# Kernel optimization log

Hardware: AMD Instinct MI355X
Metric: run time of the kernel (lower is better)

## Reference

```python
import math
import jax, jax.numpy as jnp
from jax import lax
import numpy as np

D_MODEL = 1024
BATCH = 32
SEQ = 256
DEPTH = 2
DEC_BATCH = 8
DEC_SEQ = 4096

GRID_W = 64
POS_BASE = 10000.0
N_DIR = 2
N_HEADS = 4
HEAD_DK = D_MODEL // (2 * N_HEADS)
HEAD_DV = D_MODEL // N_HEADS
DK = N_HEADS * HEAD_DK
DV = N_HEADS * HEAD_DV
GATE_RANK = 16
GATE_TAU = 16.0
CHUNK = 64
S5_WIDTH = D_MODEL // 2
S5_GROUP = 16
S5_GROUPS = S5_WIDTH // S5_GROUP
S5_STATE = 64
D_FF = 4 * D_MODEL
N_MOD = 6
EPS = 1e-6
SPLITS = (DK, DK, DV, DV, N_DIR * GATE_RANK, S5_WIDTH, D_MODEL, D_MODEL)
SPLIT_IDX = tuple(int(i) for i in np.cumsum(SPLITS)[:-1])
D_IN = int(sum(SPLITS))


def rms_norm(x, g):
    x32 = x.astype(jnp.float32)
    y = x32 * lax.rsqrt(jnp.mean(jnp.square(x32), -1, keepdims=True) + EPS) * g.astype(jnp.float32)
    return y.astype(x.dtype)


def grid_pos_embed(n_tokens, dim):
    rows = n_tokens // GRID_W
    r = jnp.repeat(jnp.arange(rows, dtype=jnp.float32), GRID_W)
    col = jnp.tile(jnp.arange(GRID_W, dtype=jnp.float32), rows)
    quarter = dim // 4
    omega = 1.0 / (POS_BASE ** (jnp.arange(quarter, dtype=jnp.float32) / quarter))
    ar = r[:, None] * omega
    ac = col[:, None] * omega
    return jnp.concatenate([jnp.sin(ar), jnp.cos(ar), jnp.sin(ac), jnp.cos(ac)], axis=-1)


def gla_scan(q, k, v, log_a, s0):
    B, T, H, _ = q.shape
    dv = v.shape[-1]
    n = T // CHUNK

    def blocks(a):
        return a.reshape(B, n, CHUNK, H, a.shape[-1]).transpose(1, 0, 3, 2, 4)

    qb, kb, vb, gb = blocks(q), blocks(k), blocks(v), blocks(log_a)
    cum = jnp.cumsum(gb, axis=3)
    total = cum[:, :, :, -1:, :]
    q_dec = qb * jnp.exp(cum)
    k_in = kb * jnp.exp(-cum)
    k_out = kb * jnp.exp(total - cum)
    mask = jnp.tril(jnp.ones((CHUNK, CHUNK), dtype=bool))
    scores = jnp.where(mask, jnp.einsum('nbhid,nbhjd->nbhij', q_dec, k_in), 0.0)
    o_intra = jnp.einsum('nbhij,nbhjv->nbhiv', scores, vb)

    def step(s, inp):
        qd, ko, vv, tot = inp
        o = jnp.einsum('bhid,bhdv->bhiv', qd, s)
        s = jnp.exp(tot[:, :, 0, :])[..., None] * s + jnp.einsum('bhjd,bhjv->bhdv', ko, vv)
        return s, o

    s_final, o_inter = lax.scan(step, s0, (q_dec, k_out, vb, total))
    o = (o_intra + o_inter).transpose(1, 0, 3, 2, 4).reshape(B, T, H, dv)
    return o, s_final


def gla_mixer(q, k, v, r, glr, w_gate_up, b_gate, norm_g, s0):
    B, T, _ = q.shape
    dtype = q.dtype
    f32 = jnp.float32
    qh = q.astype(f32).reshape(B, T, N_HEADS, HEAD_DK) * (HEAD_DK ** -0.5)
    kh = k.astype(f32).reshape(B, T, N_HEADS, HEAD_DK)
    vh = v.astype(f32).reshape(B, T, N_HEADS, HEAD_DV)
    z = jnp.einsum('btnr,nrk->btnk', glr.astype(f32).reshape(B, T, N_DIR, GATE_RANK),
                   w_gate_up.astype(f32)) + b_gate.astype(f32)
    log_a = (jax.nn.log_sigmoid(z) / GATE_TAU).reshape(B, T, N_DIR, N_HEADS, HEAD_DK)
    s0 = s0.astype(f32)
    o_f, s_f = gla_scan(qh, kh, vh, log_a[:, :, 0], s0[:, 0])
    flip = lambda a: jnp.flip(a, axis=1)
    o_b, s_b = gla_scan(flip(qh), flip(kh), flip(vh), flip(log_a[:, :, 1]), s0[:, 1])
    o = o_f + flip(o_b)
    o = o * lax.rsqrt(jnp.mean(jnp.square(o), -1, keepdims=True) + EPS) * norm_g.astype(f32)
    o = o.reshape(B, T, DV) * jax.nn.silu(r.astype(f32))
    return o.astype(dtype), jnp.stack([s_f, s_b], axis=1)


def _linear_recurrence(earlier, later):
    a_e, b_e = earlier
    a_l, b_l = later
    return a_l * a_e, a_l * b_e + b_l


def s5_direction(u, lam_re, lam_im, log_step, b_re, b_im, c_re, c_im, s0_re, s0_im):
    T = u.shape[1]
    lam = lax.complex(lam_re, lam_im)
    lam_bar = jnp.exp(lam * jnp.exp(log_step)[:, None])
    b_bar = ((lam_bar - 1.0) / lam)[..., None] * lax.complex(b_re, b_im)
    bu = jnp.einsum('btgn,gpn->tbgp', u.astype(jnp.complex64), b_bar)
    bu = bu.at[0].add(lam_bar * lax.complex(s0_re, s0_im))
    a = jnp.broadcast_to(lam_bar, (T, 1) + lam_bar.shape)
    _, s = lax.associative_scan(_linear_recurrence, (a, bu), axis=0)
    y = jnp.einsum('tbgp,gnp->btgn', s, lax.complex(c_re, c_im)).real
    return y, s[-1].real, s[-1].imag


def s5_mixer(u, s5_params, d, w_glu, b_glu, s0_re, s0_im):
    B, T, _ = u.shape
    f32 = jnp.float32
    u32 = u.astype(f32)
    ug = u32.reshape(B, T, S5_GROUPS, S5_GROUP)
    prm = [p_.astype(f32) for p_ in s5_params]
    s0_re = s0_re.astype(f32)
    s0_im = s0_im.astype(f32)
    y_f, f_re, f_im = s5_direction(ug, *[p_[0] for p_ in prm], s0_re[:, 0], s0_im[:, 0])
    y_b, b_re, b_im = s5_direction(jnp.flip(ug, 1), *[p_[1] for p_ in prm], s0_re[:, 1], s0_im[:, 1])
    y = (y_f + jnp.flip(y_b, 1)).reshape(B, T, S5_WIDTH) + d.astype(f32) * u32
    y = jax.nn.gelu(y)
    y = y * jax.nn.sigmoid(y @ w_glu.astype(f32) + b_glu.astype(f32))
    return y.astype(u.dtype), jnp.stack([f_re, b_re], axis=1), jnp.stack([f_im, b_im], axis=1)


def trunk_layer(x, mod, gla_s0, s5_s0_re, s5_s0_im, p):
    shift1, scale1, gate1, shift2, scale2, gate2 = jnp.split(mod[:, None, :], N_MOD, axis=-1)
    h = rms_norm(x, p["norm1_g"]) * (1 + scale1) + shift1
    q, k, v, r, glr, u, ga, gb = jnp.split(h @ p["w_in"], SPLIT_IDX, axis=-1)
    o_gla, gla_state = gla_mixer(q, k, v, r, glr, p["w_gate_up"], p["b_gate"], p["gla_norm_g"], gla_s0)
    o_s5, s5_re, s5_im = s5_mixer(u, p["s5"], p["s5_d"], p["w_glu"], p["b_glu"], s5_s0_re, s5_s0_im)
    merged = (jax.nn.sigmoid(ga) * (o_gla @ p["w_proj_gla"])
              + jax.nn.sigmoid(gb) * (o_s5 @ p["w_proj_s5"]))
    x = x + gate1 * (merged @ p["w_out"])
    h2 = rms_norm(x, p["norm2_g"]) * (1 + scale2) + shift2
    x = x + gate2 * (jnp.square(jax.nn.relu(h2 @ p["w_ff1"])) @ p["w_ff2"])
    return x, gla_state, s5_re, s5_im


def setup_inputs(seed: int = 0) -> dict:
    key = jax.random.key(seed)
    ks = iter(jax.random.split(key, 40))
    f32 = jnp.float32

    def nrm(shape, scale):
        return scale * jax.random.normal(next(ks), shape, f32)

    n_idx = jnp.arange(S5_STATE, dtype=f32)
    s5_shape = (DEPTH, N_DIR, S5_GROUPS, S5_STATE)
    return {
        "x_prompt": nrm((BATCH, SEQ, D_MODEL), 1.0),
        "x_sample": nrm((DEC_BATCH, DEC_SEQ, D_MODEL), 1.0),
        "c": nrm((DEC_BATCH, D_MODEL), 1.0),
        "cache_gla_state": nrm((DEC_BATCH, DEPTH, N_DIR, N_HEADS, HEAD_DK, HEAD_DV), 1.0),
        "state_s5_re": nrm((DEC_BATCH, DEPTH, N_DIR, S5_GROUPS, S5_STATE), 0.5),
        "state_s5_im": nrm((DEC_BATCH, DEPTH, N_DIR, S5_GROUPS, S5_STATE), 0.5),
        "c_ctx": nrm((D_MODEL,), 1.0),
        "w_mod": nrm((DEPTH, D_MODEL, N_MOD * D_MODEL), 0.5 * D_MODEL ** -0.5),
        "b_mod": nrm((DEPTH, N_MOD * D_MODEL), 0.02),
        "norm1_g": 1.0 + nrm((DEPTH, D_MODEL), 0.02),
        "w_in": nrm((DEPTH, D_MODEL, D_IN), D_MODEL ** -0.5),
        "w_gate_up": nrm((DEPTH, N_DIR, GATE_RANK, DK), GATE_RANK ** -0.5),
        "b_gate": nrm((DEPTH, N_DIR, DK), 0.1),
        "gla_norm_g": 1.0 + nrm((DEPTH, HEAD_DV), 0.02),
        "w_proj_gla": nrm((DEPTH, DV, D_MODEL), DV ** -0.5),
        "s5_lam_re": -0.5 + nrm(s5_shape, 0.01),
        "s5_lam_im": math.pi * n_idx + nrm(s5_shape, 0.01),
        "s5_log_step": jax.random.uniform(next(ks), (DEPTH, N_DIR, S5_GROUPS), f32,
                                          math.log(1e-3), math.log(1e-1)),
        "s5_b_re": nrm((DEPTH, N_DIR, S5_GROUPS, S5_STATE, S5_GROUP), (2 * S5_GROUP) ** -0.5),
        "s5_b_im": nrm((DEPTH, N_DIR, S5_GROUPS, S5_STATE, S5_GROUP), (2 * S5_GROUP) ** -0.5),
        "s5_c_re": nrm((DEPTH, N_DIR, S5_GROUPS, S5_GROUP, S5_STATE), S5_STATE ** -0.5),
        "s5_c_im": nrm((DEPTH, N_DIR, S5_GROUPS, S5_GROUP, S5_STATE), S5_STATE ** -0.5),
        "s5_d": nrm((DEPTH, S5_WIDTH), 0.5),
        "w_glu": nrm((DEPTH, S5_WIDTH, S5_WIDTH), S5_WIDTH ** -0.5),
        "b_glu": nrm((DEPTH, S5_WIDTH), 0.02),
        "w_proj_s5": nrm((DEPTH, S5_WIDTH, D_MODEL), S5_WIDTH ** -0.5),
        "w_out": nrm((DEPTH, D_MODEL, D_MODEL), D_MODEL ** -0.5),
        "norm2_g": 1.0 + nrm((DEPTH, D_MODEL), 0.02),
        "w_ff1": nrm((DEPTH, D_MODEL, D_FF), D_MODEL ** -0.5),
        "w_ff2": nrm((DEPTH, D_FF, D_MODEL), D_FF ** -0.5),
        "final_g": 1.0 + nrm((D_MODEL,), 0.02),
    }


def reference(x_prompt, x_sample, c, cache_gla_state, state_s5_re, state_s5_im, c_ctx,
              w_mod, b_mod, norm1_g, w_in, w_gate_up, b_gate, gla_norm_g, w_proj_gla,
              s5_lam_re, s5_lam_im, s5_log_step, s5_b_re, s5_b_im, s5_c_re, s5_c_im, s5_d,
              w_glu, b_glu, w_proj_s5, w_out, norm2_g, w_ff1, w_ff2, final_g):
    layers = [dict(norm1_g=norm1_g[l], w_in=w_in[l], w_gate_up=w_gate_up[l], b_gate=b_gate[l],
                   gla_norm_g=gla_norm_g[l], w_proj_gla=w_proj_gla[l],
                   s5=(s5_lam_re[l], s5_lam_im[l], s5_log_step[l], s5_b_re[l], s5_b_im[l],
                       s5_c_re[l], s5_c_im[l]),
                   s5_d=s5_d[l], w_glu=w_glu[l], b_glu=b_glu[l], w_proj_s5=w_proj_s5[l],
                   w_out=w_out[l], norm2_g=norm2_g[l], w_ff1=w_ff1[l], w_ff2=w_ff2[l])
              for l in range(DEPTH)]

    nb = x_prompt.shape[0]
    gla0 = jnp.zeros((nb, N_DIR, N_HEADS, HEAD_DK, HEAD_DV), jnp.float32)
    s50 = jnp.zeros((nb, N_DIR, S5_GROUPS, S5_STATE), jnp.float32)
    xc = x_prompt
    gla_list, s5_re_list, s5_im_list = [], [], []
    for l in range(DEPTH):
        mod_ctx = (jax.nn.silu(c_ctx) @ w_mod[l] + b_mod[l])[None]
        xc, g_st, s_re, s_im = trunk_layer(xc, mod_ctx, gla0, s50, s50, layers[l])
        gla_list.append(g_st)
        s5_re_list.append(s_re)
        s5_im_list.append(s_im)
    y_prompt = rms_norm(xc, final_g)
    new_gla_state = jnp.stack(gla_list, axis=1)
    new_s5_re = jnp.stack(s5_re_list, axis=1)
    new_s5_im = jnp.stack(s5_im_list, axis=1)

    xs = x_sample + grid_pos_embed(x_sample.shape[1], D_MODEL).astype(x_sample.dtype)
    for l in range(DEPTH):
        mod = jax.nn.silu(c) @ w_mod[l] + b_mod[l]
        xs, _, _, _ = trunk_layer(xs, mod, cache_gla_state[:, l], state_s5_re[:, l],
                                  state_s5_im[:, l], layers[l])
    y_sample = rms_norm(xs, final_g)

    return (y_prompt, y_sample, new_gla_state, new_s5_re, new_s5_im)
```

## Files before the change

### kernel.hip

```cpp
#include <hip/hip_runtime.h>
#include <hip/hip_cooperative_groups.h>
#include <cstdio>
namespace cg = cooperative_groups;

#ifndef MULTI_LAUNCH
#define MULTI_LAUNCH 0
#endif

#ifndef REP_MASK
#define REP_MASK 0
#endif
#ifndef PHASE_SEL
#define PHASE_SEL -1
#endif
#define EN(q) (PHASE_SEL < 0 || PHASE_SEL == (q))
#define LAS __attribute__((address_space(3)))
typedef unsigned short bf16_t;
typedef short bf16x8 __attribute__((ext_vector_type(8)));
typedef float f32x4 __attribute__((ext_vector_type(4)));
typedef unsigned u32x4 __attribute__((ext_vector_type(4)));
typedef unsigned u32x2 __attribute__((ext_vector_type(2)));

constexpr int NTHR = 512;
constexpr int TOK = 40960, TOKP = 8192;
// ... 22 lines not shown
constexpr size_t WS_R5 = 290 * MiB;
constexpr size_t WS_E = 350 * MiB;
constexpr size_t WS_R6 = 390 * MiB;
constexpr size_t WS_R1 = 430 * MiB;
constexpr size_t WS_EMAT = 454 * MiB;
constexpr size_t WS_HID = 130 * MiB;
constexpr size_t WS_END = 510 * MiB;

struct P { const float* in[31]; float* out; unsigned char* ws; int ph_lo, ph_hi; };

__device__ __forceinline__ int tid_() { int t = threadIdx.x; asm volatile("" : "+v"(t)); return t; }
__device__ __forceinline__ int bid_() { int b = blockIdx.x; asm volatile("" : "+s"(b)); return b; }
__device__ __forceinline__ int lnd(int k) { asm volatile("" : "+s"(k)); return k; }
__device__ __forceinline__ unsigned pk_bf16(float lo, float hi) { unsigned r; asm("v_cvt_pk_bf16_f32 %0, %1, %2" : "=v"(r) : "v"(lo), "v"(hi)); return r; }
__device__ __forceinline__ float bf2f(bf16_t b) { return __uint_as_float(((unsigned)b) << 16); }
__device__ __forceinline__ float bflo(unsigned w) { return __uint_as_float(w << 16); }
__device__ __forceinline__ float bfhi(unsigned w) { return __uint_as_float(w & 0xffff0000u); }
__device__ __forceinline__ bf16_t f2bf(float f) { return (bf16_t)(pk_bf16(f, 0.f) & 0xffffu); }
__device__ __forceinline__ float sigmoidf_(float x) { return 1.0f / (1.0f + __expf(-x)); }
__device__ __forceinline__ void store4bf(bf16_t* ptr, f32x4 v) { u32x2 w; w.x = pk_bf16(v[0], v[1]); w.y = pk_bf16(v[2], v[3]); *(u32x2*)ptr = w; }
__device__ __forceinline__ f32x4 load4bf(const bf16_t* ptr) { u32x2 w = *(const u32x2*)ptr; return (f32x4){bflo(w.x), bfhi(w.x), bflo(w.y), bfhi(w.y)}; }
__device__ __forceinline__ int mod_index(int tok) { return tok < TOKP ? 0 : (tok >> 12) - 1; }
__device__ __forceinline__ float wave_sum(float v) {
#pragma unroll
    for (int o = 32; o >= 1; o >>= 1) v += __shfl_xor(v, o);
    return v;
}

namespace pg8 {
constexpr int BM = 256, BK = 64, HALF = 128, HTB = HALF * BK * 2, STAGE_BYTES = 8 * HTB, NXCD = 8, WGM = 8;
__device__ __forceinline__ int lds_byte(int r, int c) { const int st = (r >> 4) * 2 + (c >> 5), rr = r & 15, cc = c & 31, ob = rr * 64 + cc * 2; return st * 1024 + (ob ^ (((ob >> 9) & 1) << 5)); }
__device__ __forceinline__ void stage_rc(int b, int& R, int& C) { const int st = b / 1024, sb = b % 1024, swz = sb ^ (((sb >> 9) & 1) << 5); R = (st >> 1) * 16 + swz / 64; C = (st & 1) * 32 + (swz % 64) / 2; }

struct Unit { int pm, pn, z; };
struct Gemm { const bf16_t* A; const bf16_t* Bt; int M, N, K, lda; size_t sA, sB; int nz; };
struct Order {
    int nM, nN, nwg, G, c, nz;
    __device__ void init(int M, int N, int nz_, int G_, int c_) { nM = M / BM; nN = N / BM; nwg = nM * nN; G = G_; c = c_; nz = nz_; }
    __device__ bool next(int i, Unit& u) const {
        const long L = (long)i * G + c; if (L >= (long)nwg * nz) return false;
        if (nz == 1) {
            int wgid = (int)L; { const int q = nwg / NXCD, r = nwg % NXCD, xcd = wgid % NXCD, off = wgid / NXCD; wgid = (xcd < r ? xcd * (q + 1) : r * (q + 1) + (xcd - r) * q) + off; }
            const int nig = WGM * nN, gid = wgid / nig, fm = gid * WGM, gsz = (nM - fm) < WGM ? (nM - fm) : WGM;
            u.pm = fm + ((wgid % nig) % gsz); u.pn = (wgid % nig) / gsz; u.z = 0;
        } else {
            const int z = (int)(L / nwg), r = (int)(L % nwg); u.z = z; u.pm = r % nM; u.pn = r / nM;
        }
        return true;
    }
};

template <class Epi>
__device__ __forceinline__ void gemm_phase(LAS unsigned char* lds, const Gemm g, const Order& S, const Epi& E) {
    const int tid = tid_(), wid = __builtin_amdgcn_readfirstlane(tid >> 6), lane = tid & 63, wr = wid >> 2, wc = wid & 3, fr = lane & 15, fq = lane >> 4;
    const int K = g.K, nt = K / BK;
    unsigned voffA[2], voffB[2];
#pragma unroll
    for (int i = 0; i < 2; ++i) { int R, C; stage_rc(tid * 16 + i * 8192, R, C); voffA[i] = (unsigned)(R * g.lda + C) * 2u; voffB[i] = (unsigned)(R * K + C) * 2u; }
    const size_t kstep = (size_t)(BK * 2);
    const size_t hstepA = (size_t)HALF * g.lda * 2, hstepB = (size_t)HALF * K * 2;
    const unsigned ldsw = (unsigned)wid * 1024u;
    const int aoff = lds_byte(wr * 64 + fr, fq * 8), boff = lds_byte(wc * 32 + fr, fq * 8);
#define PG8_SA(b, h) (((b) * 2 + (h)) * HTB)
#define PG8_SB(b, h) ((4 + (b) * 2 + (h)) * HTB)
#define PG8_STAGE(bufoff, gbase, voff) do { _Pragma("unroll") for (int _i = 0; _i < 2; ++_i) \
        __builtin_amdgcn_global_load_lds((const unsigned*)((const char*)(gbase) + (voff)[_i]), (LAS unsigned*)(lds + (bufoff) + ldsw + _i * 8192), 16, 0, 0); } while (0)
#define PG8_LDA(dst, b, h) do { _Pragma("unroll") for (int m = 0; m < 4; ++m) _Pragma("unroll") for (int k = 0; k < 2; ++k) dst[m][k] = *(const LAS bf16x8*)(lds + PG8_SA(b, h) + aoff + m * 2048 + k * 1024); } while (0)
#define PG8_LDB(dst, b, h) do { _Pragma("unroll") for (int n = 0; n < 2; ++n) _Pragma("unroll") for (int k = 0; k < 2; ++k) dst[n][k] = *(const LAS bf16x8*)(lds + PG8_SB(b, h) + boff + n * 2048 + k * 1024); } while (0)
#define PG8_MMA(ai, bj, At, Bt) do { __builtin_amdgcn_s_setprio(1); _Pragma("unroll") for (int m = 0; m < 4; ++m) _Pragma("unroll") for (int n = 0; n < 2; ++n) _Pragma("unroll") for (int k = 0; k < 2; ++k) \
        acc[ai][bj][m][n] = __builtin_amdgcn_mfma_f32_16x16x32_bf16(Bt[n][k], At[m][k], acc[ai][bj][m][n], 0, 0, 0); __builtin_amdgcn_s_setprio(0); } while (0)
#define PG8_WAIT_V(n) asm volatile("s_waitcnt vmcnt(" #n ")" ::: "memory")
#define PG8_WAIT_L(n) asm volatile("s_waitcnt lgkmcnt(" #n ")" ::: "memory")
#define PG8_BAR __builtin_amdgcn_s_barrier()
#define PG8_SCHED __builtin_amdgcn_sched_barrier(0)
    Unit cur, nxt; int ui = 0;
    if (!S.next(0, cur)) return;
    f32x4 acc[2][2][4][2];
#pragma unroll
    for (int a = 0; a < 2; ++a)
#pragma unroll
        for (int b = 0; b < 2; ++b)
#pragma unroll
            for (int m = 0; m < 4; ++m)
#pragma unroll
                for (int n = 0; n < 2; ++n) acc[a][b][m][n] = (f32x4){0.f, 0.f, 0.f, 0.f};
    bf16x8 At[4][2], B0[2][2], B1[2][2];
    const char* cA = (const char*)g.A + ((size_t)cur.z * g.sA + (size_t)cur.pm * BM * g.lda) * 2;
    const char* cB = (const char*)g.Bt + ((size_t)cur.z * g.sB + (size_t)cur.pn * BM * K) * 2;
    PG8_STAGE(PG8_SB(0, 0), cB, voffB); PG8_STAGE(PG8_SB(0, 1), cB + hstepB, voffB); PG8_STAGE(PG8_SA(0, 0), cA, voffA); PG8_STAGE(PG8_SA(0, 1), cA + hstepA, voffA);
    if (wr == 1) PG8_BAR;
    PG8_WAIT_V(2); PG8_BAR;
    PG8_STAGE(PG8_SB(1, 0), cB + kstep, voffB); PG8_STAGE(PG8_SA(1, 0), cA + kstep, voffA); PG8_STAGE(PG8_SB(1, 1), cB + hstepB + kstep, voffB);
    PG8_WAIT_V(6); PG8_BAR;
    for (;;) {
        const bool has_next = S.next(ui + 1, nxt);
        const char* nA = has_next ? (const char*)g.A + ((size_t)nxt.z * g.sA + (size_t)nxt.pm * BM * g.lda) * 2 : cA;
        const char* nB = has_next ? (const char*)g.Bt + ((size_t)nxt.z * g.sB + (size_t)nxt.pn * BM * K) * 2 : cB;
        for (int t = 0; t < nt; t += 2) {
            const bool last = (t == nt - 2);
            const char* a1 = cA + (size_t)(t + 1) * kstep;
            const char* a2 = last ? nA : cA + (size_t)(t + 2) * kstep; const char* b2 = last ? nB : cB + (size_t)(t + 2) * kstep;
            const char* a3 = a2 + kstep; const char* b3 = b2 + kstep;
            PG8_LDB(B0, 0, 0); PG8_LDB(B1, 0, 1); PG8_SCHED; PG8_LDA(At, 0, 0); PG8_STAGE(PG8_SA(1, 1), a1 + hstepA, voffA);
            PG8_WAIT_V(8); PG8_WAIT_L(0); PG8_BAR; PG8_MMA(0, 0, At, B0); PG8_MMA(0, 1, At, B1); PG8_BAR; PG8_SCHED;
            PG8_LDA(At, 0, 1); PG8_STAGE(PG8_SB(0, 0), b2, voffB); PG8_STAGE(PG8_SB(0, 1), b2 + hstepB, voffB); PG8_STAGE(PG8_SA(0, 0), a2, voffA);
            PG8_WAIT_V(8); PG8_WAIT_L(0); PG8_BAR; PG8_MMA(1, 0, At, B0); PG8_MMA(1, 1, At, B1); PG8_BAR; PG8_SCHED;
            PG8_LDB(B0, 1, 0); PG8_LDB(B1, 1, 1); PG8_SCHED; PG8_LDA(At, 1, 0); PG8_STAGE(PG8_SA(0, 1), a2 + hstepA, voffA);
            PG8_WAIT_V(8); PG8_WAIT_L(0); PG8_BAR; PG8_MMA(0, 0, At, B0); PG8_MMA(0, 1, At, B1); PG8_BAR; PG8_SCHED;
            PG8_LDA(At, 1, 1); PG8_STAGE(PG8_SB(1, 0), b3, voffB); PG8_STAGE(PG8_SB(1, 1), b3 + hstepB, voffB); PG8_STAGE(PG8_SA(1, 0), a3, voffA);
            PG8_WAIT_V(8); PG8_WAIT_L(0); PG8_BAR; PG8_MMA(1, 0, At, B0); PG8_MMA(1, 1, At, B1); PG8_BAR; PG8_SCHED;
        }
        if (wr == 0) PG8_BAR;
        E.tile(acc, cur.z, cur.pm * BM + wr * 64 + fr, cur.pn * BM + wc * 32 + 4 * fq);
        if (!has_next) break;
#pragma unroll
        for (int a = 0; a < 2; ++a)
#pragma unroll
            for (int b = 0; b < 2; ++b)
#pragma unroll
                for (int m = 0; m < 4; ++m)
#pragma unroll
                    for (int n = 0; n < 2; ++n) acc[a][b][m][n] = (f32x4){0.f, 0.f, 0.f, 0.f};
        cur = nxt; cA = nA; cB = nB; ++ui;
        if (wr == 1) PG8_BAR;
    }
    PG8_WAIT_V(0);
    PG8_BAR;
#undef PG8_SA
#undef PG8_SB
#undef PG8_STAGE
#undef PG8_LDA
#undef PG8_LDB
#undef PG8_MMA
#undef PG8_WAIT_V
#undef PG8_WAIT_L
#undef PG8_BAR
#undef PG8_SCHED
}
}

#define EPI_SIMPLE_TILE() \
    __device__ __forceinline__ void tile(const f32x4 (&acc)[2][2][4][2], int z, int row0, int col0) const { \
        _Pragma("unroll") for (int ai = 0; ai < 2; ++ai) _Pragma("unroll") for (int m = 0; m < 4; ++m) _Pragma("unroll") for (int bj = 0; bj < 2; ++bj) _Pragma("unroll") for (int n = 0; n < 2; ++n) \
            (*this)(z, row0 + ai * 128 + m * 16, col0 + bj * 128 + n * 16, acc[ai][bj][m][n]); }
#define EPI_PIPE_TILE() \
    __device__ __forceinline__ void tile(const f32x4 (&acc)[2][2][4][2], int z, int row0, int col0) const { \
        Pre pre; begin(row0, col0, pre); L buf[2][8]; \
        _Pragma("unroll") for (int mm = 0; mm < 2; ++mm) _Pragma("unroll") for (int bj = 0; bj < 2; ++bj) _Pragma("unroll") for (int n = 0; n < 2; ++n) load(row0 + mm * 16, col0 + bj * 128 + n * 16, buf[0][mm * 4 + bj * 2 + n]); \
        _Pragma("unroll") for (int b = 0; b < 4; ++b) { \
            if (b < 3) { _Pragma("unroll") for (int mm = 0; mm < 2; ++mm) _Pragma("unroll") for (int bj = 0; bj < 2; ++bj) _Pragma("unroll") for (int n = 0; n < 2; ++n) \
                load(row0 + ((b + 1) >> 1) * 128 + (((b + 1) & 1) * 2 + mm) * 16, col0 + bj * 128 + n * 16, buf[(b + 1) & 1][mm * 4 + bj * 2 + n]); } \
            _Pragma("unroll") for (int mm = 0; mm < 2; ++mm) _Pragma("unroll") for (int bj = 0; bj < 2; ++bj) _Pragma("unroll") for (int n = 0; n < 2; ++n) \
                apply(row0 + (b >> 1) * 128 + ((b & 1) * 2 + mm) * 16, col0 + bj * 128 + n * 16, acc[b >> 1][bj][(b & 1) * 2 + mm][n], buf[b & 1][mm * 4 + bj * 2 + n], pre, bj * 2 + n); } }

struct EpiPartA {
    bf16_t* Q; bf16_t* Kk; bf16_t* V; bf16_t* UG; float* GLR;
    __device__ __forceinline__ void operator()(int, int row, int col, f32x4 v) const {
        if (col < 512) store4bf(Q + (size_t)row * 512 + col, v);
        else if (col < 1024) store4bf(Kk + (size_t)row * 512 + (col - 512), v);
        else if (col < 2048) store4bf(V + (size_t)row * 1024 + (col - 1024), v);
        else if (col < 2304) { const int c = col - 2048; if (c < 32) *(f32x4*)(GLR + (size_t)row * 32 + c) = v; }
        else { const int c = col - 2304, g = c >> 4, n = c & 15, chunk = row >> 5, j = row & 31; store4bf(UG + ((size_t)(g * 1280 + chunk) * 768 + j * 16 + n), v); }
    }
    EPI_SIMPLE_TILE()
};
struct EpiE { float* E; __device__ __forceinline__ void operator()(int z, int row, int col, f32x4 v) const { *(f32x4*)(E + ((size_t)(z * 1280 + row) * 256 + col)) = v; } EPI_SIMPLE_TILE() };
struct EpiY {
    bf16_t* YB;
    __device__ __forceinline__ void operator()(int z, int row, int col, f32x4 v) const {
        const int tok = row * 32 + (col >> 4), ch = z * 16 + (col & 15);
        f32x4 o;
#pragma unroll
        for (int e = 0; e < 4; ++e) { const float x = v[e]; o[e] = x * sigmoidf_(1.5957691216f * (x + 0.044715f * x * x * x)); }
        store4bf(YB + (size_t)tok * 512 + ch, o);
    }
    EPI_SIMPLE_TILE()
};
struct EpiGLU {
    const bf16_t* YB; bf16_t* OS5; const float* bglu;
    typedef u32x2 L; struct Pre { f32x4 b[4]; };
    __device__ __forceinline__ void begin(int, int col0, Pre& pr) const {
#pragma unroll
        for (int k = 0; k < 4; ++k) pr.b[k] = *(const f32x4*)(bglu + col0 + (k >> 1) * 128 + (k & 1) * 16); }
// ... 5 lines not shown
        store4bf(OS5 + (size_t)row * 512 + col, o); }
    EPI_PIPE_TILE()
};
struct EpiPartB {
    bf16_t* R; bf16_t* GA; bf16_t* GB;
    __device__ __forceinline__ void operator()(int, int row, int col, f32x4 v) const {
        f32x4 s;
#pragma unroll
        for (int e = 0; e < 4; ++e) s[e] = sigmoidf_(v[e]);
        if (col < 1024) { store4bf(R + (size_t)row * 1024 + col, v * s); }
        else if (col < 2048) store4bf(GA + (size_t)row * 1024 + (col - 1024), s);
        else store4bf(GB + (size_t)row * 1024 + (col - 2048), s);
    }
    EPI_SIMPLE_TILE()
};
struct EpiProj1 { const bf16_t* GA; bf16_t* T1;
    typedef u32x2 L; struct Pre { int dummy; };
    __device__ __forceinline__ void begin(int, int, Pre&) const {}
    __device__ __forceinline__ void load(int row, int col, L& l) const { l = *(const u32x2*)(GA + (size_t)row * 1024 + col); }
    __device__ __forceinline__ void apply(int row, int col, f32x4 v, const L& l, const Pre&, int) const {
        const f32x4 g = (f32x4){bflo(l.x), bfhi(l.x), bflo(l.y), bfhi(l.y)}; store4bf(T1 + (size_t)row * 1024 + col, g * v); }
    EPI_PIPE_TILE()
};
struct EpiProj2 { const bf16_t* GB; bf16_t* T1;
    struct L { u32x2 t, g; }; struct Pre { int dummy; };
    __device__ __forceinline__ void begin(int, int, Pre&) const {}
    __device__ __forceinline__ void load(int row, int col, L& l) const { const size_t o = (size_t)row * 1024 + col; l.t = *(const u32x2*)(T1 + o); l.g = *(const u32x2*)(GB + o); }
    __device__ __forceinline__ void apply(int row, int col, f32x4 v, const L& l, const Pre&, int) const {
        const f32x4 g = (f32x4){bflo(l.g.x), bfhi(l.g.x), bflo(l.g.y), bfhi(l.g.y)}, t = (f32x4){bflo(l.t.x), bfhi(l.t.x), bflo(l.t.y), bfhi(l.t.y)};
        store4bf(T1 + (size_t)row * 1024 + col, t + g * v); }
    EPI_PIPE_TILE()
};
struct EpiDelta { bf16_t* Dl; const float* gate;
    __device__ __forceinline__ void tile(const f32x4 (&acc)[2][2][4][2], int, int row0, int col0) const {
        const float* gp = gate + (size_t)mod_index(row0) * 6144 + col0; f32x4 g[2][2];
#pragma unroll
        for (int bj = 0; bj < 2; ++bj)
#pragma unroll
            for (int n = 0; n < 2; ++n) g[bj][n] = *(const f32x4*)(gp + bj * 128 + n * 16);
#pragma unroll
        for (int ai = 0; ai < 2; ++ai)
#pragma unroll
            for (int m = 0; m < 4; ++m)
#pragma unroll
                for (int bj = 0; bj < 2; ++bj)
#pragma unroll
                    for (int n = 0; n < 2; ++n) store4bf(Dl + (size_t)(row0 + ai * 128 + m * 16) * 1024 + col0 + bj * 128 + n * 16, g[bj][n] * acc[ai][bj][m][n]);
    } };
struct EpiFF1 { bf16_t* H;
    __device__ __forceinline__ void operator()(int, int row, int col, f32x4 v) const {
        f32x4 o;
#pragma unroll
        for (int e = 0; e < 4; ++e) { const float r = fmaxf(v[e], 0.f); o[e] = r * r; }
        store4bf(H + (size_t)row * 4096 + col, o); }
    EPI_SIMPLE_TILE()
};

struct ConvJob { const float* src; int ld, K, c0, nvalid, ndst; bf16_t* dst; float scale; };
__device__ __forceinline__ bool conv_job(const P& p, int l, int j, ConvJob& J) {
    bf16_t* W = (bf16_t*)(p.ws + WS_W);
    const float* win = p.in[lnd(10)] + (size_t)l * 1024 * 5664;
    J.scale = 1.0f;
    switch (j) {
        case 0: J = {win, 5664, 1024, 0, 512, 512, W + W_A / 2, 0.08838834764831845f}; break;
        case 1: J = {win, 5664, 1024, 512, 512, 512, W + W_A / 2 + (size_t)512 * 1024, 1.f}; break;
        case 2: J = {win, 5664, 1024, 1024, 1024, 1024, W + W_A / 2 + (size_t)1024 * 1024, 1.f}; break;
        case 3: J = {win, 5664, 1024, 3072, 32, 256, W + W_A / 2 + (size_t)2048 * 1024, 1.f}; break;
        case 4: J = {win, 5664, 1024, 3104, 512, 512, W + W_A / 2 + (size_t)2304 * 1024, 1.f}; break;
        case 5: J = {win, 5664, 1024, 2048, 1024, 1024, W + W_B / 2, 1.f}; break;
        case 6: J = {win, 5664, 1024, 3616, 1024, 1024, W + W_B / 2 + (size_t)1024 * 1024, 1.f}; break;
        case 7: J = {win, 5664, 1024, 4640, 1024, 1024, W + W_B / 2 + (size_t)2048 * 1024, 1.f}; break;
        case 8: J = {p.in[lnd(14)] + (size_t)l * 1024 * 1024, 1024, 1024, 0, 1024, 1024, W + W_PG / 2, 1.f}; break;
        case 9: J = {p.in[lnd(23)] + (size_t)l * 512 * 512, 512, 512, 0, 512, 512, W + W_GLU / 2, 1.f}; break;
        case 10: J = {p.in[lnd(25)] + (size_t)l * 512 * 1024, 1024, 512, 0, 1024, 1024, W + W_PS / 2, 1.f}; break;
// ... 321 lines not shown
__device__ __forceinline__ void phase_gla(const P& p, int l, LAS unsigned char* lds) {
    const int tid = tid_(), grp = __builtin_amdgcn_readfirstlane(tid >> 8), gt = tid & 255, wv = __builtin_amdgcn_readfirstlane((tid >> 6) & 3), lane = tid & 63, fr = lane & 15, fq = lane >> 4;
    LAS unsigned char* gl = lds + grp * GLA_GRP;
    LAS bf16_t* sQ = (LAS bf16_t*)gl; LAS bf16_t* sK = (LAS bf16_t*)(gl + 17408); LAS bf16_t* sV = (LAS bf16_t*)(gl + 34816);
    LAS bf16_t* sP = (LAS bf16_t*)(gl + 44032); LAS bf16_t* sS = (LAS bf16_t*)(gl + 53248); LAS float* sTot = (LAS float*)(gl + 70656);
    const bf16_t* QD = grp == 0 ? (const bf16_t*)(p.ws + WS_R3) : (const bf16_t*)(p.ws + WS_R5);
    const bf16_t* KI = QD + (size_t)TOK * 512;
    const bf16_t* V = (const bf16_t*)(p.ws + WS_R4);
    const float* TOT = (const float*)(p.ws + (grp == 0 ? WS_TOTF : WS_TOTB));
    bf16_t* O = (bf16_t*)(p.ws + WS_R1);
    float* OST = p.out + (size_t)TOK * 1024;
    const int G = gridDim.x, b = bid_();
    const bool custom = (G == 256);
    const int ntask_mine = custom ? (b < 128 ? 1 : 4) : ((640 - b + G - 1) / G);
    for (int ti = 0; ti < ntask_mine; ++ti) {
        const int task = custom ? (b < 128 ? b : b + 128 * ti) : b + G * ti;
        if (task >= 640) break;
        const bool sample = task < 128;
        const int t2 = sample ? task : task - 128, xcd_ = t2 & 7, vs = (t2 >> 3) & 3, sh_ = xcd_ + 8 * (t2 >> 5), sb = sh_ >> 2, h = sh_ & 3;
        const int base = sample ? TOKP + sb * 4096 : sb * 256, nch = sample ? 64 : 4;
        f32x4 accS[2][4];
#pragma unroll
        for (int dt = 0; dt < 2; ++dt)
#pragma unroll
            for (int vt = 0; vt < 4; ++vt) {
                f32x4 a = (f32x4){0.f, 0.f, 0.f, 0.f};
                if (sample) { const float* cp = p.in[lnd(3)] + (((((size_t)sb * 2 + l) * 2 + grp) * 4 + h) * 128 + 16 * (2 * wv + dt) + 4 * fq) * 256 + vs * 64 + 16 * vt + fr;
#pragma unroll
                    for (int e = 0; e < 4; ++e) a[e] = cp[(size_t)e * 256]; }
                accS[dt][vt] = a;
                u32x2 w; w.x = pk_bf16(a[0], a[1]); w.y = pk_bf16(a[2], a[3]);
                *(LAS u32x2*)(sS + (16 * vt + fr) * 136 + 16 * (2 * wv + dt) + 4 * fq) = w;
            }
        u32x4 rq[4], rk[4], rv[2]; float rt = 0.f;
#define GLA_LOAD(ci) do { const int tb_ = base + (ci) * 64; \
        _Pragma("unroll") for (int i = 0; i < 4; ++i) { const int idx = gt + 256 * i, row = idx >> 4, c16 = idx & 15; const size_t o = (size_t)(tb_ + row) * 512 + h * 128 + c16 * 8; rq[i] = *(const u32x4*)(QD + o); rk[i] = *(const u32x4*)(KI + o); } \
        _Pragma("unroll") for (int i = 0; i < 2; ++i) { const int idx = gt + 256 * i, row = idx >> 3, c8 = idx & 7; rv[i] = *(const u32x4*)(V + (size_t)(tb_ + row) * 1024 + h * 256 + vs * 64 + c8 * 8); } \
        if (gt < 128) rt = TOT[(size_t)(tb_ >> 6) * 512 + h * 128 + gt]; } while (0)
#define GLA_STORE() do { \
        _Pragma("unroll") for (int i = 0; i < 4; ++i) { const int idx = gt + 256 * i, row = idx >> 4, c16 = idx & 15; *(LAS u32x4*)(sQ + row * 136 + c16 * 8) = rq[i]; *(LAS u32x4*)(sK + row * 136 + c16 * 8) = rk[i]; } \
        _Pragma("unroll") for (int i = 0; i < 2; ++i) { const int idx = gt + 256 * i, row = idx >> 3, c8 = idx & 7; *(LAS u32x4*)(sV + row * 72 + c8 * 8) = rv[i]; } \
        if (gt < 128) sTot[gt] = rt; } while (0)
        GLA_LOAD(grp == 0 ? 0 : nch - 1);
        GLA_STORE();
        __syncthreads();
        for (int s = 0; s < nch; ++s) {
            const int ci = grp == 0 ? s : nch - 1 - s, tb = base + ci * 64;
            const bool second = (s >= (nch >> 1));
            u32x2 oprev[4];
#pragma unroll
            for (int vt = 0; vt < 4; ++vt) oprev[vt] = *(const u32x2*)(O + (size_t)(tb + 16 * wv + fr) * 1024 + h * 256 + vs * 64 + 16 * vt + 4 * fq);
            asm volatile("" ::: "memory");
            if (s + 1 < nch) GLA_LOAD(grp == 0 ? s + 1 : nch - 2 - s);
            bf16x8 qa[4];
#pragma unroll
            for (int ks = 0; ks < 4; ++ks) qa[ks] = *(const LAS bf16x8*)(sQ + (16 * wv + fr) * 136 + 32 * ks + 8 * fq);
#pragma unroll
            for (int jt = 0; jt < 4; ++jt) {
                bf16x8 kb[4];
#pragma unroll
                for (int ks = 0; ks < 4; ++ks) kb[ks] = *(const LAS bf16x8*)(sK + (16 * jt + fr) * 136 + 32 * ks + 8 * fq);
                f32x4 acc = (f32x4){0.f, 0.f, 0.f, 0.f};
#pragma unroll
                for (int ks = 0; ks < 4; ++ks) acc = __builtin_amdgcn_mfma_f32_16x16x32_bf16(qa[ks], kb[ks], acc, 0, 0, 0);
#pragma unroll
                for (int e = 0; e < 4; ++e) { const int i = 16 * wv + 4 * fq + e, j = 16 * jt + fr; const bool keep = grp == 0 ? (j <= i) : (j >= i); sP[i * 72 + j] = f2bf(keep ? acc[e] : 0.f); }
            }
            bf16x8 vf[4][2];
#pragma unroll
            for (int vt = 0; vt < 4; ++vt)
#pragma unroll
                for (int ks = 0; ks < 2; ++ks) vf[vt][ks] = tr_frag(sV, 72, 32 * ks, 16 * vt, fr, fq);
#pragma unroll
            for (int dt = 0; dt < 2; ++dt) {
                bf16x8 kf[2];
#pragma unroll
                for (int ks = 0; ks < 2; ++ks) kf[ks] = tr_frag(sK, 136, 32 * ks, 16 * (2 * wv + dt), fr, fq);
                const f32x4 tt = *(const LAS f32x4*)(sTot + 16 * (2 * wv + dt) + 4 * fq);
                const f32x4 sc = (f32x4){__expf(tt[0]), __expf(tt[1]), __expf(tt[2]), __expf(tt[3])};
#pragma unroll
                for (int vt = 0; vt < 4; ++vt) {
#pragma unroll
                    for (int ks = 0; ks < 2; ++ks) accS[dt][vt] = __builtin_amdgcn_mfma_f32_16x16x32_bf16(kf[ks], vf[vt][ks], accS[dt][vt], 0, 0, 0);
                    accS[dt][vt] = accS[dt][vt] * sc;
                }
            }
            asm volatile("s_waitcnt lgkmcnt(0)" ::: "memory");
            {
                bf16x8 pf[2];
#pragma unroll
                for (int ks = 0; ks < 2; ++ks) pf[ks] = *(const LAS bf16x8*)(sP + (16 * wv + fr) * 72 + 32 * ks + 8 * fq);
#pragma unroll
                for (int vt = 0; vt < 4; ++vt) {
                    f32x4 acc = (f32x4){0.f, 0.f, 0.f, 0.f};
#pragma unroll
                    for (int ks = 0; ks < 2; ++ks) acc = __builtin_amdgcn_mfma_f32_16x16x32_bf16(vf[vt][ks], pf[ks], acc, 0, 0, 0);
#pragma unroll
                    for (int ks = 0; ks < 4; ++ks) { const bf16x8 sf = *(const LAS bf16x8*)(sS + (16 * vt + fr) * 136 + 32 * ks + 8 * fq);
                        acc = __builtin_amdgcn_mfma_f32_16x16x32_bf16(sf, qa[ks], acc, 0, 0, 0); }
                    { u32x2 pv = oprev[vt]; asm volatile("" : "+v"(pv));
                      if (second) acc = acc + (f32x4){bflo(pv.x), bfhi(pv.x), bflo(pv.y), bfhi(pv.y)}; }
                    store4bf(O + (size_t)(tb + 16 * wv + fr) * 1024 + h * 256 + vs * 64 + 16 * vt + 4 * fq, acc);
                }
            }
            LDS_BAR();
#pragma unroll
            for (int dt = 0; dt < 2; ++dt)
#pragma unroll
                for (int vt = 0; vt < 4; ++vt) { u32x2 w; w.x = pk_bf16(accS[dt][vt][0], accS[dt][vt][1]); w.y = pk_bf16(accS[dt][vt][2], accS[dt][vt][3]);
                    *(LAS u32x2*)(sS + (16 * vt + fr) * 136 + 16 * (2 * wv + dt) + 4 * fq) = w; }
            if (s + 1 < nch) GLA_STORE();
            if (s == (nch >> 1) - 1) { asm volatile("s_waitcnt vmcnt(0)" ::: "memory"); __syncthreads(); } else LDS_BAR();
        }
        if (!sample) {
#pragma unroll
            for (int dt = 0; dt < 2; ++dt)
#pragma unroll
                for (int vt = 0; vt < 4; ++vt) { float* op = OST + (((((size_t)sb * 2 + l) * 2 + grp) * 4 + h) * 128 + 16 * (2 * wv + dt) + 4 * fq) * 256 + vs * 64 + 16 * vt + fr;
#pragma unroll
                    for (int e = 0; e < 4; ++e) op[(size_t)e * 256] = accS[dt][vt][e]; }
        }
    }
#undef GLA_LOAD
#undef GLA_STORE
}

__device__ __forceinline__ void phase_glapost(const P& p, int l) {
    const int lane = tid_() & 63, gw = bid_() * 8 + (tid_() >> 6), nw = gridDim.x * 8;
    bf16_t* O = (bf16_t*)(p.ws + WS_R1); const bf16_t* R = (const bf16_t*)(p.ws + WS_R3);
    const float* gn = p.in[lnd(13)] + (size_t)l * 256 + (lane & 15) * 16;
    for (int row = gw; row < TOK; row += nw) {
        const size_t o = (size_t)row * 1024 + lane * 16; float x[16], r[16];
#pragma unroll
        for (int hh = 0; hh < 2; ++hh) { const u32x4 a = *(const u32x4*)(O + o + 8 * hh), c = *(const u32x4*)(R + o + 8 * hh);
            x[8 * hh + 0] = bflo(a.x); x[8 * hh + 1] = bfhi(a.x); x[8 * hh + 2] = bflo(a.y); x[8 * hh + 3] = bfhi(a.y); x[8 * hh + 4] = bflo(a.z); x[8 * hh + 5] = bfhi(a.z); x[8 * hh + 6] = bflo(a.w); x[8 * hh + 7] = bfhi(a.w);
            r[8 * hh + 0] = bflo(c.x); r[8 * hh + 1] = bfhi(c.x); r[8 * hh + 2] = bflo(c.y); r[8 * hh + 3] = bfhi(c.y); r[8 * hh + 4] = bflo(c.z); r[8 * hh + 5] = bfhi(c.z); r[8 * hh + 6] = bflo(c.w); r[8 * hh + 7] = bfhi(c.w); }
        float ss = 0.f;
#pragma unroll
        for (int e = 0; e < 16; ++e) ss += x[e] * x[e];
        ss += __shfl_xor(ss, 1); ss += __shfl_xor(ss, 2); ss += __shfl_xor(ss, 4); ss += __shfl_xor(ss, 8);
        const float rstd = rsqrtf(ss * (1.0f / 256.0f) + 1e-6f);
        float y[16];
#pragma unroll
        for (int e = 0; e < 16; ++e) y[e] = x[e] * rstd * gn[e] * r[e];
#pragma unroll
        for (int hh = 0; hh < 2; ++hh) { u32x4 w; w.x = pk_bf16(y[8 * hh], y[8 * hh + 1]); w.y = pk_bf16(y[8 * hh + 2], y[8 * hh + 3]); w.z = pk_bf16(y[8 * hh + 4], y[8 * hh + 5]); w.w = pk_bf16(y[8 * hh + 6], y[8 * hh + 7]); *(u32x4*)(O + o + 8 * hh) = w; }
    }
}


#define XB_TMO      128
#define XB_XCNT(j)  (256  + 64 * (j))
#define XB_XSUB(j)  (1280 + 64 * (j))
#define XB_XGEN(j)  (2304 + 64 * (j))
#define XB_TOP      3328
#define XB_TOPGEN   3392
#define XCD_BAR_WORDS 3456
// ... 147 lines not shown
```

Measured before the change: 5.322 ms.

## Split GEMM tail tiles into half-M units and deepen GLA chunk prefetch

The persistent GEMM scheduler now splits the final partial wave of 256x256 tiles into two half-height units, so more workgroups share the tail work. Half units skip the second A-half MFMAs and write only one half in the epilogue. The GLA scan kernel also double-buffers its chunk loads two chunks ahead and prefetches the previous output rows earlier, to hide global-memory latency. This adds register pressure and more complex control flow in the GLA loop.

```diff
diff --git a/kernel.hip b/kernel.hip
--- a/kernel.hip
+++ b/kernel.hip
@@ -78,20 +78,26 @@
 __device__ __forceinline__ int lds_byte(int r, int c) { const int st = (r >> 4) * 2 + (c >> 5), rr = r & 15, cc = c & 31, ob = rr * 64 + cc * 2; return st * 1024 + (ob ^ (((ob >> 9) & 1) << 5)); }
 __device__ __forceinline__ void stage_rc(int b, int& R, int& C) { const int st = b / 1024, sb = b % 1024, swz = sb ^ (((sb >> 9) & 1) << 5); R = (st >> 1) * 16 + swz / 64; C = (st & 1) * 32 + (swz % 64) / 2; }
 
-struct Unit { int pm, pn, z; };
+struct Unit { int pm, pn, z, hf; };
 struct Gemm { const bf16_t* A; const bf16_t* Bt; int M, N, K, lda; size_t sA, sB; int nz; };
 struct Order {
-    int nM, nN, nwg, G, c, nz;
-    __device__ void init(int M, int N, int nz_, int G_, int c_) { nM = M / BM; nN = N / BM; nwg = nM * nN; G = G_; c = c_; nz = nz_; }
-    __device__ bool next(int i, Unit& u) const {
-        const long L = (long)i * G + c; if (L >= (long)nwg * nz) return false;
+    int nM, nN, nwg, G, c, nz, nfull, rem2;
+    __device__ __forceinline__ void init(int M, int N, int nz_, int G_, int c_) { nM = M / BM; nN = N / BM; nwg = nM * nN; G = G_; c = c_; nz = nz_;
+        nfull = nwg; rem2 = 0;
+        if (nz == 1) { const int full = (nwg / G) * G, rem = nwg - full; if (rem > 0 && 2 * rem <= G) { nfull = full; rem2 = 2 * rem; } } }
+    __device__ __forceinline__ void map(int wgid, Unit& u) const {
+        { const int q = nwg / NXCD, r = nwg % NXCD, xcd = wgid % NXCD, off = wgid / NXCD; wgid = (xcd < r ? xcd * (q + 1) : r * (q + 1) + (xcd - r) * q) + off; }
+        const int nig = WGM * nN, gid = wgid / nig, fm = gid * WGM, gsz = (nM - fm) < WGM ? (nM - fm) : WGM;
+        u.pm = fm + ((wgid % nig) % gsz); u.pn = (wgid % nig) / gsz; u.z = 0; }
+    __device__ __forceinline__ bool next(int i, Unit& u) const {
+        const long L = (long)i * G + c;
         if (nz == 1) {
-            int wgid = (int)L; { const int q = nwg / NXCD, r = nwg % NXCD, xcd = wgid % NXCD, off = wgid / NXCD; wgid = (xcd < r ? xcd * (q + 1) : r * (q + 1) + (xcd - r) * q) + off; }
-            const int nig = WGM * nN, gid = wgid / nig, fm = gid * WGM, gsz = (nM - fm) < WGM ? (nM - fm) : WGM;
-            u.pm = fm + ((wgid % nig) % gsz); u.pn = (wgid % nig) / gsz; u.z = 0;
-        } else {
-            const int z = (int)(L / nwg), r = (int)(L % nwg); u.z = z; u.pm = r % nM; u.pn = r / nM;
-        }
+            if (L < nfull) { map((int)L, u); u.hf = 0; return true; }
+            const int t = (int)(L - nfull); if (t >= rem2) return false;
+            map(nfull + (t >> 1), u); u.hf = 1 + (t & 1); return true;
+        }
+        if (L >= (long)nwg * nz) return false;
+        const int z = (int)(L / nwg), r = (int)(L % nwg); u.z = z; u.pm = r % nM; u.pn = r / nM; u.hf = 0;
         return true;
     }
 };
@@ -131,7 +137,7 @@
 #pragma unroll
                 for (int n = 0; n < 2; ++n) acc[a][b][m][n] = (f32x4){0.f, 0.f, 0.f, 0.f};
     bf16x8 At[4][2], B0[2][2], B1[2][2];
-    const char* cA = (const char*)g.A + ((size_t)cur.z * g.sA + (size_t)cur.pm * BM * g.lda) * 2;
+    const char* cA = (const char*)g.A + ((size_t)cur.z * g.sA + (size_t)(cur.pm * BM + (cur.hf == 2 ? HALF : 0)) * g.lda) * 2;
     const char* cB = (const char*)g.Bt + ((size_t)cur.z * g.sB + (size_t)cur.pn * BM * K) * 2;
     PG8_STAGE(PG8_SB(0, 0), cB, voffB); PG8_STAGE(PG8_SB(0, 1), cB + hstepB, voffB); PG8_STAGE(PG8_SA(0, 0), cA, voffA); PG8_STAGE(PG8_SA(0, 1), cA + hstepA, voffA);
     if (wr == 1) PG8_BAR;
@@ -140,7 +146,8 @@
     PG8_WAIT_V(6); PG8_BAR;
     for (;;) {
         const bool has_next = S.next(ui + 1, nxt);
-        const char* nA = has_next ? (const char*)g.A + ((size_t)nxt.z * g.sA + (size_t)nxt.pm * BM * g.lda) * 2 : cA;
+        const char* nA = has_next ? (const char*)g.A + ((size_t)nxt.z * g.sA + (size_t)(nxt.pm * BM + (nxt.hf == 2 ? HALF : 0)) * g.lda) * 2 : cA;
+        const bool fullu = (cur.hf == 0);
         const char* nB = has_next ? (const char*)g.Bt + ((size_t)nxt.z * g.sB + (size_t)nxt.pn * BM * K) * 2 : cB;
         for (int t = 0; t < nt; t += 2) {
             const bool last = (t == nt - 2);
@@ -149,15 +156,16 @@
             const char* a3 = a2 + kstep; const char* b3 = b2 + kstep;
             PG8_LDB(B0, 0, 0); PG8_LDB(B1, 0, 1); PG8_SCHED; PG8_LDA(At, 0, 0); PG8_STAGE(PG8_SA(1, 1), a1 + hstepA, voffA);
             PG8_WAIT_V(8); PG8_WAIT_L(0); PG8_BAR; PG8_MMA(0, 0, At, B0); PG8_MMA(0, 1, At, B1); PG8_BAR; PG8_SCHED;
-            PG8_LDA(At, 0, 1); PG8_STAGE(PG8_SB(0, 0), b2, voffB); PG8_STAGE(PG8_SB(0, 1), b2 + hstepB, voffB); PG8_STAGE(PG8_SA(0, 0), a2, voffA);
-            PG8_WAIT_V(8); PG8_WAIT_L(0); PG8_BAR; PG8_MMA(1, 0, At, B0); PG8_MMA(1, 1, At, B1); PG8_BAR; PG8_SCHED;
+            if (fullu) PG8_LDA(At, 0, 1); PG8_STAGE(PG8_SB(0, 0), b2, voffB); PG8_STAGE(PG8_SB(0, 1), b2 + hstepB, voffB); PG8_STAGE(PG8_SA(0, 0), a2, voffA);
+            PG8_WAIT_V(8); PG8_WAIT_L(0); PG8_BAR; if (fullu) { PG8_MMA(1, 0, At, B0); PG8_MMA(1, 1, At, B1); } PG8_BAR; PG8_SCHED;
             PG8_LDB(B0, 1, 0); PG8_LDB(B1, 1, 1); PG8_SCHED; PG8_LDA(At, 1, 0); PG8_STAGE(PG8_SA(0, 1), a2 + hstepA, voffA);
             PG8_WAIT_V(8); PG8_WAIT_L(0); PG8_BAR; PG8_MMA(0, 0, At, B0); PG8_MMA(0, 1, At, B1); PG8_BAR; PG8_SCHED;
-            PG8_LDA(At, 1, 1); PG8_STAGE(PG8_SB(1, 0), b3, voffB); PG8_STAGE(PG8_SB(1, 1), b3 + hstepB, voffB); PG8_STAGE(PG8_SA(1, 0), a3, voffA);
-            PG8_WAIT_V(8); PG8_WAIT_L(0); PG8_BAR; PG8_MMA(1, 0, At, B0); PG8_MMA(1, 1, At, B1); PG8_BAR; PG8_SCHED;
+            if (fullu) PG8_LDA(At, 1, 1); PG8_STAGE(PG8_SB(1, 0), b3, voffB); PG8_STAGE(PG8_SB(1, 1), b3 + hstepB, voffB); PG8_STAGE(PG8_SA(1, 0), a3, voffA);
+            PG8_WAIT_V(8); PG8_WAIT_L(0); PG8_BAR; if (fullu) { PG8_MMA(1, 0, At, B0); PG8_MMA(1, 1, At, B1); } PG8_BAR; PG8_SCHED;
         }
         if (wr == 0) PG8_BAR;
-        E.tile(acc, cur.z, cur.pm * BM + wr * 64 + fr, cur.pn * BM + wc * 32 + 4 * fq);
+        if (fullu) E.template tile<2>(acc, cur.z, cur.pm * BM + wr * 64 + fr, cur.pn * BM + wc * 32 + 4 * fq);
+        else E.template tile<1>(acc, cur.z, cur.pm * BM + (cur.hf == 2 ? HALF : 0) + wr * 64 + fr, cur.pn * BM + wc * 32 + 4 * fq);
         if (!has_next) break;
 #pragma unroll
         for (int a = 0; a < 2; ++a)
@@ -186,15 +194,15 @@
 }
 
 #define EPI_SIMPLE_TILE() \
-    __device__ __forceinline__ void tile(const f32x4 (&acc)[2][2][4][2], int z, int row0, int col0) const { \
-        _Pragma("unroll") for (int ai = 0; ai < 2; ++ai) _Pragma("unroll") for (int m = 0; m < 4; ++m) _Pragma("unroll") for (int bj = 0; bj < 2; ++bj) _Pragma("unroll") for (int n = 0; n < 2; ++n) \
+    template <int NAI> __device__ __forceinline__ void tile(const f32x4 (&acc)[2][2][4][2], int z, int row0, int col0) const { \
+        _Pragma("unroll") for (int ai = 0; ai < NAI; ++ai) _Pragma("unroll") for (int m = 0; m < 4; ++m) _Pragma("unroll") for (int bj = 0; bj < 2; ++bj) _Pragma("unroll") for (int n = 0; n < 2; ++n) \
             (*this)(z, row0 + ai * 128 + m * 16, col0 + bj * 128 + n * 16, acc[ai][bj][m][n]); }
 #define EPI_PIPE_TILE() \
-    __device__ __forceinline__ void tile(const f32x4 (&acc)[2][2][4][2], int z, int row0, int col0) const { \
+    template <int NAI> __device__ __forceinline__ void tile(const f32x4 (&acc)[2][2][4][2], int z, int row0, int col0) const { \
         Pre pre; begin(row0, col0, pre); L buf[2][8]; \
         _Pragma("unroll") for (int mm = 0; mm < 2; ++mm) _Pragma("unroll") for (int bj = 0; bj < 2; ++bj) _Pragma("unroll") for (int n = 0; n < 2; ++n) load(row0 + mm * 16, col0 + bj * 128 + n * 16, buf[0][mm * 4 + bj * 2 + n]); \
-        _Pragma("unroll") for (int b = 0; b < 4; ++b) { \
-            if (b < 3) { _Pragma("unroll") for (int mm = 0; mm < 2; ++mm) _Pragma("unroll") for (int bj = 0; bj < 2; ++bj) _Pragma("unroll") for (int n = 0; n < 2; ++n) \
+        _Pragma("unroll") for (int b = 0; b < 2 * NAI; ++b) { \
+            if (b < 2 * NAI - 1) { _Pragma("unroll") for (int mm = 0; mm < 2; ++mm) _Pragma("unroll") for (int bj = 0; bj < 2; ++bj) _Pragma("unroll") for (int n = 0; n < 2; ++n) \
                 load(row0 + ((b + 1) >> 1) * 128 + (((b + 1) & 1) * 2 + mm) * 16, col0 + bj * 128 + n * 16, buf[(b + 1) & 1][mm * 4 + bj * 2 + n]); } \
             _Pragma("unroll") for (int mm = 0; mm < 2; ++mm) _Pragma("unroll") for (int bj = 0; bj < 2; ++bj) _Pragma("unroll") for (int n = 0; n < 2; ++n) \
                 apply(row0 + (b >> 1) * 128 + ((b & 1) * 2 + mm) * 16, col0 + bj * 128 + n * 16, acc[b >> 1][bj][(b & 1) * 2 + mm][n], buf[b & 1][mm * 4 + bj * 2 + n], pre, bj * 2 + n); } }
@@ -266,14 +274,14 @@
     EPI_PIPE_TILE()
 };
 struct EpiDelta { bf16_t* Dl; const float* gate;
-    __device__ __forceinline__ void tile(const f32x4 (&acc)[2][2][4][2], int, int row0, int col0) const {
+    template <int NAI> __device__ __forceinline__ void tile(const f32x4 (&acc)[2][2][4][2], int, int row0, int col0) const {
         const float* gp = gate + (size_t)mod_index(row0) * 6144 + col0; f32x4 g[2][2];
 #pragma unroll
         for (int bj = 0; bj < 2; ++bj)
 #pragma unroll
             for (int n = 0; n < 2; ++n) g[bj][n] = *(const f32x4*)(gp + bj * 128 + n * 16);
 #pragma unroll
-        for (int ai = 0; ai < 2; ++ai)
+        for (int ai = 0; ai < NAI; ++ai)
 #pragma unroll
             for (int m = 0; m < 4; ++m)
 #pragma unroll
@@ -661,27 +669,39 @@
                 u32x2 w; w.x = pk_bf16(a[0], a[1]); w.y = pk_bf16(a[2], a[3]);
                 *(LAS u32x2*)(sS + (16 * vt + fr) * 136 + 16 * (2 * wv + dt) + 4 * fq) = w;
             }
-        u32x4 rq[4], rk[4], rv[2]; float rt = 0.f;
-#define GLA_LOAD(ci) do { const int tb_ = base + (ci) * 64; \
-        _Pragma("unroll") for (int i = 0; i < 4; ++i) { const int idx = gt + 256 * i, row = idx >> 4, c16 = idx & 15; const size_t o = (size_t)(tb_ + row) * 512 + h * 128 + c16 * 8; rq[i] = *(const u32x4*)(QD + o); rk[i] = *(const u32x4*)(KI + o); } \
-        _Pragma("unroll") for (int i = 0; i < 2; ++i) { const int idx = gt + 256 * i, row = idx >> 3, c8 = idx & 7; rv[i] = *(const u32x4*)(V + (size_t)(tb_ + row) * 1024 + h * 256 + vs * 64 + c8 * 8); } \
-        if (gt < 128) rt = TOT[(size_t)(tb_ >> 6) * 512 + h * 128 + gt]; } while (0)
-#define GLA_STORE() do { \
-        _Pragma("unroll") for (int i = 0; i < 4; ++i) { const int idx = gt + 256 * i, row = idx >> 4, c16 = idx & 15; *(LAS u32x4*)(sQ + row * 136 + c16 * 8) = rq[i]; *(LAS u32x4*)(sK + row * 136 + c16 * 8) = rk[i]; } \
-        _Pragma("unroll") for (int i = 0; i < 2; ++i) { const int idx = gt + 256 * i, row = idx >> 3, c8 = idx & 7; *(LAS u32x4*)(sV + row * 72 + c8 * 8) = rv[i]; } \
-        if (gt < 128) sTot[gt] = rt; } while (0)
-        GLA_LOAD(grp == 0 ? 0 : nch - 1);
-        GLA_STORE();
+        u32x4 rq[2][4], rk[2][4], rv[2][2]; float rt[2] = {0.f, 0.f};
+        u32x2 oprev[2][4];
+#pragma unroll
+        for (int u = 0; u < 2; ++u)
+#pragma unroll
+            for (int vt = 0; vt < 4; ++vt) oprev[u][vt] = (u32x2){0u, 0u};
+#define GLA_CHUNK(st) (grp == 0 ? (st) : nch - 1 - (st))
+#define GLA_LOAD(U, ci) do { const int tb_ = base + (ci) * 64; \
+        _Pragma("unroll") for (int i = 0; i < 4; ++i) { const int idx = gt + 256 * i, row = idx >> 4, c16 = idx & 15; const size_t o = (size_t)(tb_ + row) * 512 + h * 128 + c16 * 8; rq[U][i] = *(const u32x4*)(QD + o); rk[U][i] = *(const u32x4*)(KI + o); } \
+        _Pragma("unroll") for (int i = 0; i < 2; ++i) { const int idx = gt + 256 * i, row = idx >> 3, c8 = idx & 7; rv[U][i] = *(const u32x4*)(V + (size_t)(tb_ + row) * 1024 + h * 256 + vs * 64 + c8 * 8); } \
+        if (gt < 128) rt[U] = TOT[(size_t)(tb_ >> 6) * 512 + h * 128 + gt]; } while (0)
+#define GLA_STORE(U) do { \
+        _Pragma("unroll") for (int i = 0; i < 4; ++i) { const int idx = gt + 256 * i, row = idx >> 4, c16 = idx & 15; *(LAS u32x4*)(sQ + row * 136 + c16 * 8) = rq[U][i]; *(LAS u32x4*)(sK + row * 136 + c16 * 8) = rk[U][i]; } \
+        _Pragma("unroll") for (int i = 0; i < 2; ++i) { const int idx = gt + 256 * i, row = idx >> 3, c8 = idx & 7; *(LAS u32x4*)(sV + row * 72 + c8 * 8) = rv[U][i]; } \
+        if (gt < 128) sTot[gt] = rt[U]; } while (0)
+#define GLA_OLOAD(U, st) do { const int tb_ = base + GLA_CHUNK(st) * 64; \
+        _Pragma("unroll") for (int vt = 0; vt < 4; ++vt) oprev[U][vt] = *(const u32x2*)(O + (size_t)(tb_ + 16 * wv + fr) * 1024 + h * 256 + vs * 64 + 16 * vt + 4 * fq); } while (0)
+        GLA_LOAD(0, GLA_CHUNK(0));
+        GLA_STORE(0);
+        GLA_LOAD(1, GLA_CHUNK(1));
         __syncthreads();
-        for (int s = 0; s < nch; ++s) {
-            const int ci = grp == 0 ? s : nch - 1 - s, tb = base + ci * 64;
-            const bool second = (s >= (nch >> 1));
-            u32x2 oprev[4];
-#pragma unroll
-            for (int vt = 0; vt < 4; ++vt) oprev[vt] = *(const u32x2*)(O + (size_t)(tb + 16 * wv + fr) * 1024 + h * 256 + vs * 64 + 16 * vt + 4 * fq);
+        const int half = nch >> 1;
+        for (int s0 = 0; s0 < nch; s0 += 2) {
+#pragma unroll
+          for (int u = 0; u < 2; ++u) {
+            const int s = s0 + u;
+            const int ci = GLA_CHUNK(s), tb = base + ci * 64;
+            const bool second = (s >= half);
+            if (s == half) GLA_OLOAD(u, s);
+            if (s + 1 < nch && s + 1 > half) GLA_OLOAD(u ^ 1, s + 1);
             asm volatile("" ::: "memory");
-            if (s + 1 < nch) GLA_LOAD(grp == 0 ? s + 1 : nch - 2 - s);
-            bf16x8 qa[4];
+            if (s + 2 < nch) GLA_LOAD(u, GLA_CHUNK(s + 2));
+            { bf16x8 qa[4];
 #pragma unroll
             for (int ks = 0; ks < 4; ++ks) qa[ks] = *(const LAS bf16x8*)(sQ + (16 * wv + fr) * 136 + 32 * ks + 8 * fq);
 #pragma unroll
@@ -694,7 +714,8 @@
                 for (int ks = 0; ks < 4; ++ks) acc = __builtin_amdgcn_mfma_f32_16x16x32_bf16(qa[ks], kb[ks], acc, 0, 0, 0);
 #pragma unroll
                 for (int e = 0; e < 4; ++e) { const int i = 16 * wv + 4 * fq + e, j = 16 * jt + fr; const bool keep = grp == 0 ? (j <= i) : (j >= i); sP[i * 72 + j] = f2bf(keep ? acc[e] : 0.f); }
-            }
+            } }
+            asm volatile("" ::: "memory");
             bf16x8 vf[4][2];
 #pragma unroll
             for (int vt = 0; vt < 4; ++vt)
@@ -719,6 +740,9 @@
                 bf16x8 pf[2];
 #pragma unroll
                 for (int ks = 0; ks < 2; ++ks) pf[ks] = *(const LAS bf16x8*)(sP + (16 * wv + fr) * 72 + 32 * ks + 8 * fq);
+                bf16x8 qf[4];
+#pragma unroll
+                for (int ks = 0; ks < 4; ++ks) qf[ks] = *(const LAS bf16x8*)(sQ + (16 * wv + fr) * 136 + 32 * ks + 8 * fq);
 #pragma unroll
                 for (int vt = 0; vt < 4; ++vt) {
                     f32x4 acc = (f32x4){0.f, 0.f, 0.f, 0.f};
@@ -726,8 +750,8 @@
                     for (int ks = 0; ks < 2; ++ks) acc = __builtin_amdgcn_mfma_f32_16x16x32_bf16(vf[vt][ks], pf[ks], acc, 0, 0, 0);
 #pragma unroll
                     for (int ks = 0; ks < 4; ++ks) { const bf16x8 sf = *(const LAS bf16x8*)(sS + (16 * vt + fr) * 136 + 32 * ks + 8 * fq);
-                        acc = __builtin_amdgcn_mfma_f32_16x16x32_bf16(sf, qa[ks], acc, 0, 0, 0); }
-                    { u32x2 pv = oprev[vt]; asm volatile("" : "+v"(pv));
+                        acc = __builtin_amdgcn_mfma_f32_16x16x32_bf16(sf, qf[ks], acc, 0, 0, 0); }
+                    { u32x2 pv = oprev[u][vt]; asm volatile("" : "+v"(pv));
                       if (second) acc = acc + (f32x4){bflo(pv.x), bfhi(pv.x), bflo(pv.y), bfhi(pv.y)}; }
                     store4bf(O + (size_t)(tb + 16 * wv + fr) * 1024 + h * 256 + vs * 64 + 16 * vt + 4 * fq, acc);
                 }
@@ -738,8 +762,9 @@
 #pragma unroll
                 for (int vt = 0; vt < 4; ++vt) { u32x2 w; w.x = pk_bf16(accS[dt][vt][0], accS[dt][vt][1]); w.y = pk_bf16(accS[dt][vt][2], accS[dt][vt][3]);
                     *(LAS u32x2*)(sS + (16 * vt + fr) * 136 + 16 * (2 * wv + dt) + 4 * fq) = w; }
-            if (s + 1 < nch) GLA_STORE();
-            if (s == (nch >> 1) - 1) { asm volatile("s_waitcnt vmcnt(0)" ::: "memory"); __syncthreads(); } else LDS_BAR();
+            if (s + 1 < nch) GLA_STORE(u ^ 1);
+            if (s == half - 1) { asm volatile("s_waitcnt vmcnt(0)" ::: "memory"); __syncthreads(); } else LDS_BAR();
+          }
         }
         if (!sample) {
 #pragma unroll
@@ -752,6 +777,8 @@
     }
 #undef GLA_LOAD
 #undef GLA_STORE
+#undef GLA_OLOAD
+#undef GLA_CHUNK
 }
 
 __device__ __forceinline__ void phase_glapost(const P& p, int l) {
```

After: 5.242 ms. About the same (-1.5%).
